# Kernel tuning notes

Hardware: AMD Instinct MI355X
Metric: run time of the kernel (lower is better)

The kernel has to match this reference:

```python
import math
import jax
import jax.numpy as jnp
from jax import lax

D_MODEL = 2048
BATCH = 4
SEQ = 4096
DEPTH = 2

GRID_W = 64
CTX_LEN = 256
BRANCH_W = D_MODEL // 2
N_BRANCH = 3
MLA_NOPE = 128
MLA_ROPE = 64
MLA_V = 128
MLA_HEADS = BRANCH_W // MLA_V
MLA_Q_LORA = 512
MLA_KV_LORA = 512
ROPE_THETA = 10000.0
Q_BLOCK = 128
RWKV_HEAD = 64
RWKV_HEADS = BRANCH_W // RWKV_HEAD
RWKV_W = BRANCH_W
RWKV_DECAY_LORA = 64
RWKV_A_LORA = 64
RWKV_GATE_LORA = 160
RWKV_CONV = 3
RWKV_GN_EPS = 64e-5
L2_EPS = 1e-12
S5_WIDTH = BRANCH_W
S5_GROUP = 16
S5_GROUPS = S5_WIDTH // S5_GROUP
S5_STATE = 64
S5_DT_MIN = 1e-3
S5_DT_MAX = 1e-1
D_FF = 4 * D_MODEL
NORM_EPS = 1e-6
IN_SPLITS = (MLA_Q_LORA, MLA_KV_LORA, MLA_ROPE,
             RWKV_W, RWKV_W, RWKV_W,
             RWKV_DECAY_LORA, RWKV_DECAY_LORA, RWKV_A_LORA, RWKV_A_LORA, RWKV_GATE_LORA,
             S5_WIDTH, N_BRANCH * D_MODEL)
N_IN = sum(IN_SPLITS)


def rms_norm(x, g, eps=NORM_EPS):
    xf = x.astype(jnp.float32)
    y = xf * lax.rsqrt(jnp.mean(xf * xf, axis=-1, keepdims=True) + eps)
    return (y * g.astype(jnp.float32)).astype(x.dtype)


def modulate(h, shift, scale):
    return h * (1.0 + scale) + shift


def split_cols(z):
    out, start = [], 0
    for n in IN_SPLITS:
        out.append(z[..., start:start + n])
        start += n
    return out


def axial_rope_tables(rows, dtype):
    row = jnp.repeat(jnp.arange(rows, dtype=jnp.float32), GRID_W)
    col = jnp.tile(jnp.arange(GRID_W, dtype=jnp.float32), rows)
    n_freq = MLA_ROPE // 4
    inv = ROPE_THETA ** (-jnp.arange(n_freq, dtype=jnp.float32) / n_freq)
    ang = jnp.concatenate([row[:, None] * inv, col[:, None] * inv], axis=-1)
    return jnp.cos(ang).astype(dtype), jnp.sin(ang).astype(dtype)


def apply_rope(x, cos, sin):
    cos = cos[None, :, None, :]
    sin = sin[None, :, None, :]
    x1, x2 = jnp.split(x, 2, axis=-1)
    return jnp.concatenate([x1 * cos - x2 * sin, x1 * sin + x2 * cos], axis=-1)


def mla_queries(cq, q_lora_g, w_uq, qn_nope_g, qn_rope_g, rope):
    b, t, _ = cq.shape
    q = (rms_norm(cq, q_lora_g) @ w_uq).reshape(b, t, MLA_HEADS, MLA_NOPE + MLA_ROPE)
    q_nope = rms_norm(q[..., :MLA_NOPE], qn_nope_g)
    q_rope = rms_norm(q[..., MLA_NOPE:], qn_rope_g)
    if rope is not None:
        q_rope = apply_rope(q_rope, rope[0], rope[1])
    return jnp.concatenate([q_nope, q_rope], axis=-1)


def mla_keys_values(ckv, kr, kv_lora_g, w_ukv, kn_nope_g, kn_rope_g, rope):
    b, t, _ = ckv.shape
    kv = (rms_norm(ckv, kv_lora_g) @ w_ukv).reshape(b, t, MLA_HEADS, MLA_NOPE + MLA_V)
    k_nope = rms_norm(kv[..., :MLA_NOPE], kn_nope_g)
    k_rope = rms_norm(kr, kn_rope_g)[:, :, None, :]
    if rope is not None:
        k_rope = apply_rope(k_rope, rope[0], rope[1])
    k = jnp.concatenate([k_nope, jnp.broadcast_to(k_rope, (b, t, MLA_HEADS, MLA_ROPE))], axis=-1)
    return k, kv[..., MLA_NOPE:]


def softmax_attend(q, k, v):
    s = jnp.einsum('bqhd,bkhd->bhqk', q, k).astype(jnp.float32) * (1.0 / math.sqrt(q.shape[-1]))
    p = jax.nn.softmax(s, axis=-1).astype(v.dtype)
    return jnp.einsum('bhqk,bkhd->bqhd', p, v)


def blocked_attend(q, k, v):
    b, t, h, d = q.shape
    nb = t // Q_BLOCK
    qb = q.reshape(b, nb, Q_BLOCK, h, d).transpose(1, 0, 2, 3, 4)
    o = lax.map(lambda qi: softmax_attend(qi, k, v), qb)
    return o.transpose(1, 0, 2, 3, 4).reshape(b, t, h * v.shape[-1])


def centred_dwconv(x, w):
    return lax.conv_general_dilated(x, w[:, None, :].astype(x.dtype), window_strides=(1,), padding='SAME',
                                    dimension_numbers=('NWC', 'WIO', 'NWC'), feature_group_count=x.shape[-1])


def rwkv7_scan(r, decay, k, v, kk, a, s0, reverse, readout):
    f32 = jnp.float32
    xs = [jnp.swapaxes(z, 0, 1).astype(f32) for z in (r, decay, k, v, kk, a)]

    def step(S, inp):
        r_t, w_t, k_t, v_t, kk_t, a_t = inp
        sa = jnp.einsum('bhij,bhj->bhi', S, -kk_t)
        S = (S * w_t[:, :, None, :] + sa[..., None] * (kk_t * a_t)[:, :, None, :]
             + v_t[..., None] * k_t[:, :, None, :])
        y = jnp.einsum('bhij,bhj->bhi', S, r_t) if readout else None
        return S, y

    s, ys = lax.scan(step, s0, xs, reverse=reverse)
    return (jnp.swapaxes(ys, 0, 1) if readout else None), s


def rwkv_branch(r, k, v, wd, ad, gd, conv_w, w0, w2, a0, a2, g2, k_k, k_a, r_k, ln_g, ln_b, s0, readout):
    b, t, _ = r.shape
    heads = lambda z: z.reshape(b, t, RWKV_HEADS, RWKV_HEAD)
    r, k, v = jnp.split(centred_dwconv(jnp.concatenate([r, k, v], axis=-1), conv_w), 3, axis=-1)
    kk = heads(k * k_k).astype(jnp.float32)
    kk = kk * lax.rsqrt(jnp.sum(kk * kk, axis=-1, keepdims=True) + L2_EPS)
    ys, states, k_reps = [], [], []
    for d in range(2):
        w_log = -jax.nn.softplus(-(w0[d] + jnp.tanh(wd[d]) @ w2[d])) - 0.5
        decay = jnp.exp(-jnp.exp(w_log))
        a = jax.nn.sigmoid(a0[d] + ad[d] @ a2[d])
        k_rep = heads(k * (1.0 + (a - 1.0) * k_a))
        y, s = rwkv7_scan(heads(r), heads(decay), k_rep, heads(v), kk, heads(a), s0[d], d == 1, readout)
        ys.append(y)
        states.append(s)
        k_reps.append(k_rep)
    if not readout:
        return None, states
    y = ys[0] + ys[1]
    mu = jnp.mean(y, axis=-1, keepdims=True)
    var = jnp.mean(jnp.square(y - mu), axis=-1, keepdims=True)
    yn = ((y - mu) * lax.rsqrt(var + RWKV_GN_EPS)).reshape(b, t, RWKV_W) * ln_g + ln_b
    k_bonus = 0.5 * (k_reps[0] + k_reps[1])
    bonus = (jnp.sum(heads(r) * k_bonus * r_k, axis=-1, keepdims=True) * heads(v)).reshape(b, t, RWKV_W)
    out = (yn + bonus) * (jax.nn.sigmoid(gd) @ g2)
    return out.astype(r.dtype), states


def s5_discretise(lam_re, lam_im, log_dt, b_re, b_im):
    f32 = jnp.float32
    lam_re, lam_im, b_re, b_im = (z.astype(f32) for z in (lam_re, lam_im, b_re, b_im))
    dt = jnp.exp(log_dt.astype(f32))[:, None]
    mag = jnp.exp(lam_re * dt)
    a_re = mag * jnp.cos(lam_im * dt)
    a_im = mag * jnp.sin(lam_im * dt)
    den = lam_re * lam_re + lam_im * lam_im
    q_re = ((a_re - 1.0) * lam_re + a_im * lam_im) / den
    q_im = (a_im * lam_re - (a_re - 1.0) * lam_im) / den
    bb_re = q_re[..., None] * b_re - q_im[..., None] * b_im
    bb_im = q_re[..., None] * b_im + q_im[..., None] * b_re
    return a_re, a_im, bb_re, bb_im


def complex_linear_combine(e1, e2):
    a1r, a1i, b1r, b1i = e1
    a2r, a2i, b2r, b2i = e2
    return (a2r * a1r - a2i * a1i, a2r * a1i + a2i * a1r,
            a2r * b1r - a2i * b1i + b2r, a2r * b1i + a2i * b1r + b2i)


def s5_states(u, a_re, a_im, bb_re, bb_im, h0, reverse):
    bu_re = jnp.einsum('gpi,tbgi->tbgp', bb_re, u)
    bu_im = jnp.einsum('gpi,tbgi->tbgp', bb_im, u)
    if h0 is not None:
        h0_re, h0_im = h0
        first = -1 if reverse else 0
        bu_re = bu_re.at[first].add(a_re * h0_re - a_im * h0_im)
        bu_im = bu_im.at[first].add(a_re * h0_im + a_im * h0_re)
    t = u.shape[0]
    a_re_t = jnp.broadcast_to(a_re, (t, 1) + a_re.shape)
    a_im_t = jnp.broadcast_to(a_im, (t, 1) + a_im.shape)
    _, _, h_re, h_im = lax.associative_scan(complex_linear_combine, (a_re_t, a_im_t, bu_re, bu_im),
                                            reverse=reverse, axis=0)
    return h_re, h_im


def s5_branch(u, lam_re, lam_im, log_dt, b_re, b_im, c_re, c_im, d_skip, glu_w, glu_b, h0, readout):
    b, t, _ = u.shape
    f32 = jnp.float32
    ut = jnp.swapaxes(u, 0, 1).astype(f32).reshape(t, b, S5_GROUPS, S5_GROUP)
    ys, finals = [], []
    for d in range(2):
        rev = d == 1
        a_re, a_im, bb_re, bb_im = s5_discretise(lam_re[d], lam_im[d], log_dt[d], b_re[d], b_im[d])
        h_re, h_im = s5_states(ut, a_re, a_im, bb_re, bb_im, None if h0 is None else h0[d], rev)
        fin = 0 if rev else -1
        finals.append((h_re[fin], h_im[fin]))
        if readout:
            ys.append(jnp.einsum('gip,tbgp->tbgi', c_re[d].astype(f32), h_re)
                      - jnp.einsum('gip,tbgp->tbgi', c_im[d].astype(f32), h_im))
    if not readout:
        return None, finals
    y = jnp.swapaxes(ys[0] + ys[1], 0, 1).reshape(b, t, S5_WIDTH) + d_skip * u.astype(f32)
    z = jax.nn.gelu(y)
    out = z * jax.nn.sigmoid(z @ glu_w.astype(f32) + glu_b)
    return out.astype(u.dtype), finals


def gated_merge(gate_logits, branches, w_branch, w_out):
    b, t, _ = gate_logits.shape
    gates = jax.nn.sigmoid(gate_logits).reshape(b, t, N_BRANCH, D_MODEL)
    proj = jnp.einsum('btnc,ncd->btnd', jnp.stack(branches, axis=2), w_branch)
    return jnp.einsum('btnd,btnd->btd', gates, proj) @ w_out


def sq_relu_mlp(h, w1, w2):
    return jnp.square(jax.nn.relu(h @ w1)) @ w2


def setup_inputs(seed: int = 0) -> dict:
    key = jax.random.key(seed)
    ks = iter(jax.random.split(key, 48))
    f32 = jnp.float32
    L, D = DEPTH, D_MODEL

    def nrm(shape, scale):
        return scale * jax.random.normal(next(ks), shape, f32)

    def gain(shape):
        return 1.0 + nrm(shape, 0.02)

    n_frac = jnp.arange(RWKV_W, dtype=f32) / (RWKV_W - 1)
# ... rest of the reference not shown
```

## Files before the change

kernel.hip:

```cpp
#include <hip/hip_runtime.h>
#include <hip/hip_cooperative_groups.h>
#include <stdint.h>
#include <cstdio>
namespace cg = cooperative_groups;

#ifndef MULTI_LAUNCH
#define MULTI_LAUNCH 0
#endif

typedef unsigned short bf16;
using bf16x8 = __attribute__((ext_vector_type(8))) short;
using f32x4 = __attribute__((ext_vector_type(4))) float;
using f32x16 = __attribute__((ext_vector_type(16))) float;

#define DEV __device__ __forceinline__
constexpr int NT = 512, NW = 8;

constexpr int DM = 2048, ML = 16384, MC = 1024, MT = 17408, NIN = 11744, DFF = 8192, NKEY = 4352;
constexpr int C_CQ = 0, C_CKV = 512, C_KR = 1024, C_R = 1088, C_WD = 4160, C_AD = 4288, C_GD = 4416, C_U = 4576, C_GATE = 5600;

constexpr size_t OW_IN = 0;
constexpr size_t OW_UQ = OW_IN + (size_t)NIN * 2048;
constexpr size_t OW_UKV = OW_UQ + 1536 * 512;
constexpr size_t OW_W2 = OW_UKV + 2048 * 512;
constexpr size_t OW_A2 = OW_W2 + 2 * 1024 * 64;
constexpr size_t OW_G2 = OW_A2 + 2 * 1024 * 64;
constexpr size_t OW_GLU = OW_G2 + 1024 * 192;
constexpr size_t OW_BR = OW_GLU + 1024 * 1024;
constexpr size_t OW_OUT = OW_BR + (size_t)3 * 2048 * 1024;
constexpr size_t OW_M1 = OW_OUT + (size_t)2048 * 2048;
constexpr size_t OW_M2 = OW_M1 + (size_t)8192 * 2048;
constexpr size_t OW_END = OW_M2 + (size_t)8192 * 2048;

constexpr size_t SZ1K = (size_t)MT * 1024 * 2;
constexpr size_t B_WB = 0;
constexpr size_t B_HB = B_WB + OW_END * 2;
constexpr size_t B_ZB = B_HB + (size_t)MT * 2048 * 2;
constexpr size_t B_QB = B_ZB + (size_t)MT * NIN * 2;
constexpr size_t B_KN = B_QB + (size_t)MT * 1536 * 2;
constexpr size_t B_VT = B_KN + SZ1K;
constexpr size_t B_KR = B_VT + SZ1K;
constexpr size_t B_AF = B_KR + (size_t)MT * 64 * 2;
constexpr size_t B_AB = B_AF + SZ1K;
constexpr size_t B_GB = B_AB + SZ1K;
constexpr size_t B_SY = B_GB + SZ1K;
constexpr size_t B_XC = B_SY + SZ1K;
constexpr size_t B_MOD = B_XC + (size_t)MC * 2048 * 4;
constexpr size_t B_CNT = B_MOD + (size_t)2 * 5 * 12288 * 4;
constexpr size_t B_FLG = B_CNT + 256;
constexpr size_t B_END = B_FLG + 4096;

struct Params {
  const float* in[42];
  float* out;
  char* ws;
};

typedef __attribute__((ext_vector_type(2))) __bf16 hbf2;
DEV bf16 f2bf(float f) {
  __bf16 h = (__bf16)f;
  return *(unsigned short*)&h;
}
DEV float bf2f(bf16 h) { return __uint_as_float(((uint32_t)h) << 16); }
DEV uint32_t pack2(float a, float b) {
  hbf2 v;
  v[0] = (__bf16)a;
  v[1] = (__bf16)b;
  return *(uint32_t*)&v;
}
DEV float wsum(float v) {
#pragma unroll
  for (int o = 32; o > 0; o >>= 1) v += __shfl_xor(v, o);
  return v;
}
DEV float dpp_xor1(float v) {
  int i = __float_as_int(v);
  return __int_as_float(__builtin_amdgcn_update_dpp(0, i, 0xB1, 0xF, 0xF, true));
}
DEV float dpp_xor2(float v) {
  int i = __float_as_int(v);
  return __int_as_float(__builtin_amdgcn_update_dpp(0, i, 0x4E, 0xF, 0xF, true));
}
DEV float sigmoidf_(float x) { return __builtin_amdgcn_rcpf(1.f + __expf(-x)); }

DEV void phase_mod(int tidv, int bidv, const Params& p, char* smem) {
  float* s_in = (float*)smem;
  float* red = s_in + 5 * 2048;
  float* mod = (float*)(p.ws + B_MOD);
  for (int i = tidv; i < 5 * 2048; i += NT) {
    int r = i >> 11, k = i & 2047;
    float v = r < 4 ? p.in[1][r * 2048 + k] : p.in[3][k];
    s_in[i] = v / (1.f + expf(-v));
  }
  __syncthreads();
  int kg = tidv >> 6, c = tidv & 63;
  for (int task = bidv; task < 2 * 192; task += gridDim.x) {
    int l = task / 192, n = (task % 192) * 64 + c;
    const float* w = p.in[4] + (size_t)l * 2048 * 12288 + n;
    float a0 = 0, a1 = 0, a2 = 0, a3 = 0, a4 = 0;
    int kb = kg * 256;
#pragma unroll 8
    for (int k = 0; k < 256; k++) {
      float wv = w[(size_t)(kb + k) * 12288];
      a0 += s_in[kb + k] * wv;
      a1 += s_in[2048 + kb + k] * wv;
      a2 += s_in[4096 + kb + k] * wv;
      a3 += s_in[6144 + kb + k] * wv;
      a4 += s_in[8192 + kb + k] * wv;
    }
    red[(kg * 5 + 0) * 64 + c] = a0;
    red[(kg * 5 + 1) * 64 + c] = a1;
    red[(kg * 5 + 2) * 64 + c] = a2;
    red[(kg * 5 + 3) * 64 + c] = a3;
    red[(kg * 5 + 4) * 64 + c] = a4;
    __syncthreads();
    if (kg == 0) {
      float bias = p.in[5][l * 12288 + n];
#pragma unroll
      for (int r = 0; r < 5; r++) {
        float v = 0.f;
#pragma unroll
        for (int g = 0; g < 8; g++) v += red[(g * 5 + r) * 64 + c];
        mod[(size_t)(l * 5 + r) * 12288 + n] = v + bias;
      }
    }
    __syncthreads();
  }
}

DEV void convT(int tidv, int bidv, const float* __restrict__ src, bf16* __restrict__ dst, int K, int N, const float* __restrict__ gain, char* smem, int dK = 0) {
  if (dK == 0) dK = K;
  float* t = (float*)smem;
  int tk = (K + 63) >> 6, tn = (N + 63) >> 6;
  for (int tile = bidv; tile < tk * tn; tile += gridDim.x) {
    int k0 = (tile / tn) * 64, n0 = (tile % tn) * 64;
    __syncthreads();
#pragma unroll 4
    for (int i = 0; i < 8; i++) {
      int kk = i * 8 + (tidv >> 6), nn = tidv & 63;
      float v = 0.f;
      if (k0 + kk < K && n0 + nn < N) {
        v = src[(size_t)(k0 + kk) * N + n0 + nn];
        if (gain) v *= gain[k0 + kk];
      }
      t[kk * 65 + nn] = v;
    }
    __syncthreads();
    {
      int c = tidv;
      int nn = c >> 3, kc = c & 7;
      if (n0 + nn < N && k0 + kc * 8 < dK) {
        uint4 o;
        o.x = pack2(t[(kc * 8 + 0) * 65 + nn], t[(kc * 8 + 1) * 65 + nn]);
        o.y = pack2(t[(kc * 8 + 2) * 65 + nn], t[(kc * 8 + 3) * 65 + nn]);
        o.z = pack2(t[(kc * 8 + 4) * 65 + nn], t[(kc * 8 + 5) * 65 + nn]);
        o.w = pack2(t[(kc * 8 + 6) * 65 + nn], t[(kc * 8 + 7) * 65 + nn]);
        *(uint4*)(dst + (size_t)(n0 + nn) * dK + k0 + kc * 8) = o;
      }
    }
  }
}

DEV void phase_convw(int tidv, int bidv, const Params& p, int l, char* smem) {
  bf16* wb = (bf16*)(p.ws + B_WB);
  convT(tidv, bidv, p.in[8] + (size_t)l * 2048 * NIN, wb + OW_IN, 2048, NIN, nullptr, smem);
  convT(tidv, bidv, p.in[40] + (size_t)l * 2048 * 8192, wb + OW_M1, 2048, 8192, nullptr, smem);
  convT(tidv, bidv, p.in[41] + (size_t)l * 8192 * 2048, wb + OW_M2, 8192, 2048, nullptr, smem);
  for (int n = 0; n < 3; n++)
    convT(tidv, bidv, p.in[38] + (size_t)(l * 3 + n) * 1024 * 2048, wb + OW_BR + (size_t)n * 2048 * 1024, 1024, 2048, nullptr, smem);
  convT(tidv, bidv, p.in[39] + (size_t)l * 2048 * 2048, wb + OW_OUT, 2048, 2048, nullptr, smem);
  convT(tidv, bidv, p.in[11] + (size_t)l * 512 * 1536, wb + OW_UQ, 512, 1536, p.in[9] + l * 512, smem);
  convT(tidv, bidv, p.in[12] + (size_t)l * 512 * 2048, wb + OW_UKV, 512, 2048, p.in[10] + l * 512, smem);
  convT(tidv, bidv, p.in[36] + (size_t)l * 1024 * 1024, wb + OW_GLU, 1024, 1024, nullptr, smem);
  for (int d = 0; d < 2; d++) {
    convT(tidv, bidv, p.in[19] + (size_t)(l * 2 + d) * 64 * 1024, wb + OW_W2 + (size_t)d * 65536, 64, 1024, nullptr, smem);
    convT(tidv, bidv, p.in[21] + (size_t)(l * 2 + d) * 64 * 1024, wb + OW_A2 + (size_t)d * 65536, 64, 1024, nullptr, smem);
  }
  convT(tidv, bidv, p.in[22] + (size_t)l * 160 * 1024, wb + OW_G2, 160, 1024, nullptr, smem, 192);
}

DEV void phase_norm(int tidv, int bidv, const float* xlat, const float* xctx, const float* g, const float* mod, int shOff, int scOff, bf16* H, int nrows) {
  int wave = tidv >> 6, lane = tidv & 63;
  for (int row = bidv * NW + wave; row < nrows; row += gridDim.x * NW) {
    const float* x = row < ML ? xlat + (size_t)row * 2048 : xctx + (size_t)(row - ML) * 2048;
    int b = row < ML ? (row >> 12) : 4;
    const float* sh = mod + b * 12288 + shOff;
    const float* sc = mod + b * 12288 + scOff;
    float4 v[8];
    float ss = 0.f;
#pragma unroll
    for (int i = 0; i < 8; i++) {
      v[i] = *(const float4*)(x + i * 256 + lane * 4);
      ss += v[i].x * v[i].x + v[i].y * v[i].y + v[i].z * v[i].z + v[i].w * v[i].w;
    }
    ss = wsum(ss);
    float rinv = rsqrtf(ss * (1.f / 2048.f) + 1e-6f);
#pragma unroll
    for (int i = 0; i < 8; i++) {
      int c = i * 256 + lane * 4;
      float4 g4 = *(const float4*)(g + c), s4 = *(const float4*)(sc + c), h4 = *(const float4*)(sh + c);
      float y0 = v[i].x * rinv * g4.x * (1.f + s4.x) + h4.x;
      float y1 = v[i].y * rinv * g4.y * (1.f + s4.y) + h4.y;
      float y2 = v[i].z * rinv * g4.z * (1.f + s4.z) + h4.z;
      float y3 = v[i].w * rinv * g4.w * (1.f + s4.w) + h4.w;
      uint2 o;
      o.x = pack2(y0, y1);
      o.y = pack2(y2, y3);
      *(uint2*)(H + (size_t)row * 2048 + c) = o;
    }
  }
}

constexpr int LDT = 72;
constexpr int GA_BYTES = 256 * LDT * 2;
constexpr int GSTAGE = 512 * LDT * 2;
constexpr int SM_RINV = 2 * GSTAGE;
constexpr int SM_ITEM = SM_RINV + 1024;
constexpr int LDS_BYTES = SM_ITEM + 16;
DEV float sumsq8(uint4 r) {
  float s = 0.f, x;
  x = bf2f((bf16)(r.x & 0xffff)); s += x * x; x = bf2f((bf16)(r.x >> 16)); s += x * x;
  x = bf2f((bf16)(r.y & 0xffff)); s += x * x; x = bf2f((bf16)(r.y >> 16)); s += x * x;
  x = bf2f((bf16)(r.z & 0xffff)); s += x * x; x = bf2f((bf16)(r.z >> 16)); s += x * x;
  x = bf2f((bf16)(r.w & 0xffff)); s += x * x; x = bf2f((bf16)(r.w >> 16)); s += x * x;
  return s;
}

template <bool ROWNORM>
DEV void gemm_mainloop(int tidv, int bidv, const bf16* __restrict__ A, int lda, bool amap, const bf16* __restrict__ Bt, int K, int N, int m0, int n0,
                       char* smem, f32x16 (&acc)[4][2]) {
  float* srinv = (float*)(smem + SM_RINV);
  const int tid = tidv, lane = tid & 63, wave = tid >> 6;
  const int wm = wave >> 2, wn = wave & 3;
  const int lr = tid >> 3, kc = tid & 7;
// ... 252 lines not shown
          int row = m0 + r, col = n0 + half * 128 + ch * 4;
          int b = row < ML ? (row >> 12) : 4;
          float4 g = *(const float4*)(mod + b * 12288 + GOFF + col);
          const float* xi;
          if constexpr (MODE == G_OUT) xi = row < ML ? xin_lat + (size_t)row * 2048 : xin_ctx + (size_t)(row - ML) * 2048;
          else xi = row < ML ? xout_lat + (size_t)row * 2048 : xout_ctx + (size_t)(row - ML) * 2048;
          float* xo = row < ML ? xout_lat + (size_t)row * 2048 : xout_ctx + (size_t)(row - ML) * 2048;
          float4 x = *(const float4*)(xi + col);
          f32x4 v = *(const f32x4*)(tilef + (size_t)r * 132 + ch * 4);
          x.x += g.x * v[0]; x.y += g.y * v[1]; x.z += g.z * v[2]; x.w += g.w * v[3];
          *(float4*)(xo + col) = x;
        }
        __syncthreads();
      }
    }
    if constexpr (MODE == G_MG0 || MODE == G_MG1 || MODE == G_MG2) {
      constexpr int nb = MODE - G_MG0;
      bf16* MG = (bf16*)(ws + B_HB);
      __syncthreads();
#pragma unroll 2
      for (int it = 0; it < 16; it++) {
        int c = it * NT + tidv;
        int r = c >> 5, ch = c & 31;
        int col = n0 + ch * 8;
        uint4 pv = *(const uint4*)(smem + ((size_t)r * 264 + ch * 8) * 2);
        uint4 gv = *(const uint4*)(Z + (size_t)(m0 + r) * NIN + C_GATE + nb * 2048 + col);
        f32x4 p0 = unpack4(uint2{pv.x, pv.y}), p1 = unpack4(uint2{pv.z, pv.w});
        f32x4 g0 = unpack4(uint2{gv.x, gv.y}), g1 = unpack4(uint2{gv.z, gv.w});
        f32x4 o0 = g0 * p0, o1 = g1 * p1;
        if constexpr (nb > 0) {
          uint4 qv = *(const uint4*)(MG + (size_t)(m0 + r) * 2048 + col);
          o0 += unpack4(uint2{qv.x, qv.y});
          o1 += unpack4(uint2{qv.z, qv.w});
        }
        uint2 a = pack4(o0), b = pack4(o1);
        *(uint4*)(MG + (size_t)(m0 + r) * 2048 + col) = uint4{a.x, a.y, b.x, b.y};
      }
    }
    if constexpr (MODE == G_IN || MODE == G_GLU || MODE == G_M1) {
      bf16* dst;
      int ld;
      if constexpr (MODE == G_IN || MODE == G_GLU) { dst = Z; ld = NIN; }
      else { dst = Z; ld = DFF; }
      __syncthreads();
#pragma unroll 4
      for (int it = 0; it < 16; it++) {
        int c = it * NT + tidv;
        int r = c >> 5, ch = c & 31;
        int col = n0 + ch * 8;
        if (col < N) *(uint4*)(dst + (size_t)(m0 + r) * ld + col) = *(const uint4*)(smem + ((size_t)r * 264 + ch * 8) * 2);
      }
    }
  }
}

DEV void phase_mla_post(int tidv, int bidv, const Params& p, int l) {
  char* ws = p.ws;
  const float* qng = p.in[13] + l * 128;
  const float* qrg = p.in[14] + l * 64;
  const float* kng = p.in[15] + l * 128;
  const float* krg = p.in[16] + l * 64;
  bf16* QB = (bf16*)(ws + B_QB);
  bf16* KN = (bf16*)(ws + B_KN);
  bf16* KR = (bf16*)(ws + B_KR);
  const bf16* Z = (const bf16*)(ws + B_ZB);
  const int wave = tidv >> 6, lane = tidv & 63;
  const float QS = 1.4426950408889634f * 0.07216878364870322f;
  const int idx = lane & 31;
  const float inv = powf(10000.f, -(float)(idx & 15) / 16.f);
  const float gq0 = qng[2 * lane], gq1 = qng[2 * lane + 1], gk0 = kng[2 * lane], gk1 = kng[2 * lane + 1];
  const float gqr = qrg[lane], gkr = krg[lane];
  for (int row = bidv * NW + wave; row < MT; row += gridDim.x * NW) {
    bool lat = row < ML;
    int t = row & 4095;
    float pos = (idx < 16) ? (float)(t >> 6) : (float)(t & 63);
    float ang = pos * inv;
    float cs = 1.f, sn = 0.f;
    if (lat) { cs = cosf(ang); sn = sinf(ang); }
#pragma unroll 1
    for (int h = 0; h < 8; h++) {
      bf16* q = QB + (size_t)row * 1536 + h * 192;
      uint32_t u = *(const uint32_t*)(q + 2 * lane);
      float x0 = bf2f((bf16)(u & 0xffff)), x1 = bf2f((bf16)(u >> 16));
      float ss = wsum(x0 * x0 + x1 * x1);
      float rinv = rsqrtf(ss * (1.f / 128.f) + 1e-6f) * QS;
      *(uint32_t*)(q + 2 * lane) = pack2(x0 * rinv * gq0, x1 * rinv * gq1);
      float xr = bf2f(q[128 + lane]);
      float ss2 = wsum(xr * xr);
      float y = xr * rsqrtf(ss2 * (1.f / 64.f) + 1e-6f) * gqr;
      float yp = __shfl_xor(y, 32);
      float o = lane < 32 ? (y * cs - yp * sn) : (yp * sn + y * cs);
      q[128 + lane] = f2bf(o * QS);
      bf16* k = KN + (size_t)row * 1024 + h * 128;
      uint32_t uk = *(const uint32_t*)(k + 2 * lane);
      float k0 = bf2f((bf16)(uk & 0xffff)), k1 = bf2f((bf16)(uk >> 16));
      float ssk = wsum(k0 * k0 + k1 * k1);
      float rk = rsqrtf(ssk * (1.f / 128.f) + 1e-6f);
      *(uint32_t*)(k + 2 * lane) = pack2(k0 * rk * gk0, k1 * rk * gk1);
    }
    {
      float xr = bf2f(Z[(size_t)row * NIN + C_KR + lane]);
      float ss2 = wsum(xr * xr);
      float y = xr * rsqrtf(ss2 * (1.f / 64.f) + 1e-6f) * gkr;
      float yp = __shfl_xor(y, 32);
      float o = lane < 32 ? (y * cs - yp * sn) : (yp * sn + y * cs);
      KR[(size_t)row * 64 + lane] = f2bf(o);
    }
  }
}

DEV void step_row(int s, int d, int b, int& row, int& tau, int& len) {
  if (s < 256) { tau = d ? 255 - s : s; len = 256; row = ML + b * 256 + tau; }
  else { int q = s - 256; tau = d ? 4095 - q : q; len = 4096; row = b * 4096 + tau; }
}

struct RwPre { bf16 r0, r1, r2, k0, k1, k2, v0, v1, v2, a, e; };

DEV void rwkv_fetch(RwPre& q, const bf16* Z, const bf16* AD, const bf16* ED, int s, int d, int b, int ch) {
  int row, tau, len;
  step_row(s, d, b, row, tau, len);
  const bf16* z = Z + (size_t)row * NIN + C_R + ch;
  q.r1 = z[0]; q.k1 = z[1024]; q.v1 = z[2048];
  q.r0 = 0; q.k0 = 0; q.v0 = 0; q.r2 = 0; q.k2 = 0; q.v2 = 0;
  if (tau > 0) { const bf16* zm = z - NIN; q.r0 = zm[0]; q.k0 = zm[1024]; q.v0 = zm[2048]; }
  if (tau < len - 1) { const bf16* zp = z + NIN; q.r2 = zp[0]; q.k2 = zp[1024]; q.v2 = zp[2048]; }
  q.a = AD[(size_t)row * 1024 + ch];
  q.e = ED[(size_t)row * 1024 + ch];
}

typedef float f2v __attribute__((ext_vector_type(2)));
DEV float dpp_hmirror(float v) {
  int i = __float_as_int(v);
  return __int_as_float(__builtin_amdgcn_update_dpp(0, i, 0x141, 0xF, 0xF, true));
}
DEV f2v lo2(float4 v) { return f2v{v.x, v.y}; }
DEV f2v hi2(float4 v) { return f2v{v.z, v.w}; }

DEV void rwkv_scan(int tidv, int bidv, const Params& p, int l, int chain, char* smem, int dry) {
  char* ws = p.ws;
  float* op = (float*)smem;
  float* vb = op + 16 * 320;
  float* yb = vb + 16 * 64;
  const int tid = tidv, wave = tid >> 6, lane = tid & 63;
  const int d = chain & 1, h = (chain >> 1) & 15, b = chain >> 5;
  const int ch = h * 64 + lane;
  const float* cw = p.in[17] + (size_t)l * 3 * 3072;
  const float cr0 = cw[ch], cr1 = cw[3072 + ch], cr2 = cw[6144 + ch];
  const float ck0 = cw[1024 + ch], ck1 = cw[3072 + 1024 + ch], ck2 = cw[6144 + 1024 + ch];
  const float cv0 = cw[2048 + ch], cv1 = cw[3072 + 2048 + ch], cv2 = cw[6144 + 2048 + ch];
  const float kkc = p.in[23][l * 1024 + ch], kac = p.in[24][l * 1024 + ch];
  const bf16* Z = (const bf16*)(ws + B_ZB);
  bf16* ED = (bf16*)(ws + B_HB + (size_t)d * SZ1K);
  const bf16* AD = (const bf16*)(ws + (d ? B_AB : B_AF));
  f2v S0 = {0.f, 0.f}, S1 = {0.f, 0.f}, S2 = {0.f, 0.f}, S3 = {0.f, 0.f};
  const int ri = lane >> 3, jo = lane & 7, irow = wave * 8 + ri;
  RwPre pre[2];
#pragma unroll
  for (int si = 0; si < 2; si++) rwkv_fetch(pre[si], Z, AD, ED, wave * 2 + si, d, b, ch);
  for (int chunk = 0; chunk < 272; chunk++) {
#pragma unroll
    for (int si = 0; si < 2; si++) {
      int t = wave * 2 + si;
      const RwPre& q = pre[si];
      float rr = cr0 * bf2f(q.r0) + cr1 * bf2f(q.r1) + cr2 * bf2f(q.r2);
      float kk_ = ck0 * bf2f(q.k0) + ck1 * bf2f(q.k1) + ck2 * bf2f(q.k2);
      float vv = cv0 * bf2f(q.v0) + cv1 * bf2f(q.v1) + cv2 * bf2f(q.v2);
      float kkv = kk_ * kkc;
      float ssq = wsum(kkv * kkv);
      float kn = kkv * rsqrtf(ssq + 1e-12f);
      float a = bf2f(q.a);
      float w = __expf(-bf2f(q.e));
      float krep = kk_ * (1.f + (a - 1.f) * kac);
      float* o = op + t * 320;
      o[lane] = w;
      o[64 + lane] = kn * a;
      o[128 + lane] = krep;
      o[192 + lane] = -kn;
      o[256 + lane] = rr;
      vb[t * 64 + lane] = vv;
    }
    __syncthreads();
    if (chunk + 1 < 272) {
#pragma unroll
      for (int si = 0; si < 2; si++) rwkv_fetch(pre[si], Z, AD, ED, (chunk + 1) * 16 + wave * 2 + si, d, b, ch);
    }
    {
      const float4* o4 = (const float4*)(op + jo * 8);
      float4 n0 = o4[48], n1 = o4[49];
#pragma unroll 4
      for (int t = 0; t < 16; t++) {
        const float4* ot = o4 + t * 80;
        const float4 w0 = ot[0], w1 = ot[1];
        const float4 a0 = ot[16], a1 = ot[17];
        const float4 k0 = ot[32], k1 = ot[33];
        const float4 r0 = ot[64], r1 = ot[65];
        const float vi = vb[t * 64 + irow];
        const int tn = t < 15 ? t + 1 : 15;
        const float4* on = o4 + tn * 80;
        const float4 m0 = on[48], m1 = on[49];
        f2v sv = S0 * lo2(n0) + S1 * hi2(n0) + (S2 * lo2(n1) + S3 * hi2(n1));
        float sa = sv.x + sv.y;
        sa += dpp_xor1(sa);
        sa += dpp_xor2(sa);
        sa += dpp_hmirror(sa);
        const f2v sa2 = {sa, sa}, vi2 = {vi, vi};
        S0 = S0 * lo2(w0) + sa2 * lo2(a0) + vi2 * lo2(k0);
        S1 = S1 * hi2(w0) + sa2 * hi2(a0) + vi2 * hi2(k0);
        S2 = S2 * lo2(w1) + sa2 * lo2(a1) + vi2 * lo2(k1);
        S3 = S3 * hi2(w1) + sa2 * hi2(a1) + vi2 * hi2(k1);
        f2v yv = S0 * lo2(r0) + S1 * hi2(r0) + (S2 * lo2(r1) + S3 * hi2(r1));
        yb[(t * 64 + irow) * 8 + jo] = yv.x + yv.y;
        n0 = m0; n1 = m1;
      }
    }
    __syncthreads();
#pragma unroll
    for (int it = 0; it < 2; it++) {
      int idx = it * NT + tid;
      int t = idx >> 6, i = idx & 63;
      int row, tau, len;
      step_row(chunk * 16 + t, d, b, row, tau, len);
      size_t off = (size_t)row * 1024 + h * 64 + i;
      bf16* yd = dry ? (bf16*)(ws + B_END) + (off & 0x3fffff) : ED + off;
      const float4 ya = *(const float4*)(yb + (t * 64 + i) * 8), yc = *(const float4*)(yb + (t * 64 + i) * 8 + 4);
      *yd = f2bf(((ya.x + ya.y) + (ya.z + ya.w)) + ((yc.x + yc.y) + (yc.z + yc.w)));
    }
  }
}

DEV void s5_scan(int tidv, int bidv, const Params& p, int l, int chain, char* smemw, int dry) {
  char* ws = p.ws;
  const int lane = tidv & 63;
  const int d = chain & 1, g = (chain >> 1) & 63, b = chain >> 7;
  float* ub = (float*)smemw;
  float* hb = ub + 256;
  const size_t pg = (size_t)(l * 2 + d) * 64 + g;
  const float lre = p.in[28][pg * 64 + lane], lim = p.in[29][pg * 64 + lane];
  const float dt = expf(p.in[30][pg]);
  const float mag = expf(lre * dt);
  const float are = mag * cosf(lim * dt), aim = mag * sinf(lim * dt);
  const float den = lre * lre + lim * lim;
  const float qre = ((are - 1.f) * lre + aim * lim) / den;
  const float qim = (aim * lre - (are - 1.f) * lim) / den;
  float bbre[16], bbim[16];
  {
    const float* br = p.in[31] + (pg * 64 + lane) * 16;
    const float* bi = p.in[32] + (pg * 64 + lane) * 16;
#pragma unroll
    for (int i = 0; i < 16; i++) {
      float x = br[i], y = bi[i];
      bbre[i] = qre * x - qim * y;
      bbim[i] = qre * y + qim * x;
    }
  }
  bf16x8 cfr[4];
  {
    const int i = lane & 15, quad = lane >> 4;
    const float* cre = p.in[33] + (pg * 16 + i) * 64;
    const float* cim = p.in[34] + (pg * 16 + i) * 64;
#pragma unroll
    for (int ks = 0; ks < 4; ks++)
#pragma unroll
      for (int j = 0; j < 8; j++) {
        int k = ks * 32 + quad * 8 + j;
        float c = ks < 2 ? cre[k] : -cim[k - 64];
        cfr[ks][j] = (short)f2bf(c);
      }
  }
  float hre = 0.f, him = 0.f;
  const bf16* Z = (const bf16*)(ws + B_ZB);
  const int tt = lane >> 2, i0 = (lane & 3) * 4;
  uint2 unext;
  {
    int row, tau, len;
    step_row(tt, d, b, row, tau, len);
    unext = *(const uint2*)(Z + (size_t)row * NIN + C_U + g * 16 + i0);
  }
  for (int chunk = 0; chunk < 272; chunk++) {
    {
      uint2 u = unext;
      float4 f;
      f.x = bf2f((bf16)(u.x & 0xffff)); f.y = bf2f((bf16)(u.x >> 16));
      f.z = bf2f((bf16)(u.y & 0xffff)); f.w = bf2f((bf16)(u.y >> 16));
      *(float4*)(ub + tt * 16 + i0) = f;
    }
    __syncthreads();
    if (chunk + 1 < 272) {
      int row, tau, len;
      step_row((chunk + 1) * 16 + tt, d, b, row, tau, len);
      unext = *(const uint2*)(Z + (size_t)row * NIN + C_U + g * 16 + i0);
    }
#pragma unroll 2
    for (int t = 0; t < 16; t++) {
      const float* u = ub + t * 16;
      float br0 = 0.f, bi0 = 0.f;
#pragma unroll
      for (int i = 0; i < 16; i++) { float uv = u[i]; br0 += bbre[i] * uv; bi0 += bbim[i] * uv; }
      float nr = are * hre - aim * him + br0;
      float ni = are * him + aim * hre + bi0;
      hre = nr; him = ni;
      hb[t * 132 + lane] = hre;
      hb[t * 132 + 64 + lane] = him;
    }
    __syncthreads();
    {
      f32x4 yacc = {0.f, 0.f, 0.f, 0.f};
      const float* hr = hb + (lane & 15) * 132 + (lane >> 4) * 8;
#pragma unroll
      for (int ks = 0; ks < 4; ks++) {
        float4 x0 = *(const float4*)(hr + ks * 32), x1 = *(const float4*)(hr + ks * 32 + 4);
        union { bf16x8 v; uint32_t u[4]; } af;
        af.u[0] = pack2(x0.x, x0.y); af.u[1] = pack2(x0.z, x0.w);
        af.u[2] = pack2(x1.x, x1.y); af.u[3] = pack2(x1.z, x1.w);
        yacc = __builtin_amdgcn_mfma_f32_16x16x32_bf16(af.v, cfr[ks], yacc, 0, 0, 0);
      }
      const int ii = lane & 15;
#pragma unroll
      for (int r = 0; r < 4; r++) {
        int row, tau, len;
        step_row(chunk * 16 + (lane >> 4) * 4 + r, d, b, row, tau, len);
        bf16* dst = d == 0 ? (bf16*)(ws + B_SY) + (size_t)row * 1024 + g * 16 + ii : (bf16*)(ws + B_ZB) + (size_t)row * NIN + g * 16 + ii;
        if (dry) dst = (bf16*)(ws + B_END) + ((((size_t)row * 1024 + g * 16 + ii)) & 0x3fffff);
        *dst = f2bf(yacc[r]);
      }
    }
    __syncthreads();
  }
}

DEV int perm23(int r) { return (r & 0x13) | ((r & 4) << 1) | ((r & 8) >> 1); }

DEV void attn_item(int tidv, int bidv, const Params& p, int item, bool ctxq, char* smem, int dry) {
  char* ws = p.ws;
  bf16* sK = (bf16*)smem;
  bf16* sV = sK + 64 * 200;
  const int tid = tidv, wave = tid >> 6, lane = tid & 63;
  const int r = lane & 31, hf = lane >> 5;
  int b, hd, qt;
  if (!ctxq) { b = item >> 7; hd = (item >> 4) & 7; qt = item & 15; }
  else { b = item >> 3; hd = item & 7; qt = 0; }
  const int qrow0 = ctxq ? ML + b * 256 : b * 4096 + qt * 256;
  const int kt0 = ctxq ? 64 : 0, kt1 = 68;
  bf16* QB = (bf16*)(ws + B_QB);
  const bf16* KN = (const bf16*)(ws + B_KN);
  const bf16* KR = (const bf16*)(ws + B_KR);
  const bf16* VT = (const bf16*)(ws + B_VT);
  bf16x8 qf[12];
  {
    const bf16* qp = QB + (size_t)(qrow0 + wave * 32 + r) * 1536 + hd * 192 + hf * 8;
#pragma unroll
    for (int kk = 0; kk < 12; kk++) qf[kk] = *(const bf16x8*)(qp + kk * 16);
  }
  f32x16 oacc[4];
#pragma unroll
  for (int i = 0; i < 4; i++)
#pragma unroll
    for (int e = 0; e < 16; e++) oacc[i][e] = 0.f;
  float mrun = -1e30f, lrun = 0.f;
  const int pr = perm23(r);
  for (int kt = kt0; kt < kt1; kt++) {
    __syncthreads();
    const int key0 = kt * 64;
    const int rowbase = key0 < 4096 ? b * 4096 + key0 : ML + b * 256 + (key0 - 4096);
    {
      const char* bk = (const char*)(KN + (size_t)rowbase * 1024 + hd * 128);
      const char* br = (const char*)(KR + (size_t)rowbase * 64);
      const char* bv = (const char*)(VT + ((size_t)((b * 8 + hd) * 128)) * NKEY + key0);
      const uint32_t vo_n = (uint32_t)((tid >> 4) * 2048 + (tid & 15) * 16);
      const uint32_t lo_n = (uint32_t)((tid >> 4) * 400 + (tid & 15) * 16);
      const uint32_t vo_r = (uint32_t)((tid >> 3) * 128 + (tid & 7) * 16);
      const uint32_t lo_r = (uint32_t)((tid >> 3) * 400 + 256 + (tid & 7) * 16);
      const uint32_t vo_v = (uint32_t)((tid >> 3) * (NKEY * 2) + (tid & 7) * 16);
      const uint32_t lo_v = (uint32_t)((tid >> 3) * 144 + (tid & 7) * 16);
      uint4 t0 = *(const uint4*)(bk + vo_n);
      uint4 t1 = *(const uint4*)(bk + 32 * 2048 + vo_n);
      uint4 t4 = *(const uint4*)(br + vo_r);
      uint4 u0 = *(const uint4*)(bv + vo_v);
      uint4 u1 = *(const uint4*)(bv + (size_t)64 * NKEY * 2 + vo_v);
      *(uint4*)((char*)sK + lo_n) = t0;
      *(uint4*)((char*)sK + 32 * 400 + lo_n) = t1;
      *(uint4*)((char*)sK + lo_r) = t4;
      *(uint4*)((char*)sV + lo_v) = u0;
      *(uint4*)((char*)sV + 64 * 144 + lo_v) = u1;
    }
    __syncthreads();
    f32x16 sacc[2];
#pragma unroll
    for (int m = 0; m < 2; m++) {
#pragma unroll
      for (int e = 0; e < 16; e++) sacc[m][e] = 0.f;
      const bf16* kp = sK + (m * 32 + pr) * 200 + hf * 8;
#pragma unroll
      for (int kk = 0; kk < 12; kk++) {
        bf16x8 kf = *(const bf16x8*)(kp + kk * 16);
        sacc[m] = __builtin_amdgcn_mfma_f32_32x32x16_bf16(kf, qf[kk], sacc[m], 0, 0, 0);
        if ((kk & 3) == 3) __builtin_amdgcn_sched_barrier(0);
      }
      __builtin_amdgcn_sched_barrier(0);
    }
    float tmax = sacc[0][0];
#pragma unroll
    for (int e = 1; e < 16; e++) tmax = fmaxf(tmax, sacc[0][e]);
#pragma unroll
    for (int e = 0; e < 16; e++) tmax = fmaxf(tmax, sacc[1][e]);
    tmax = fmaxf(tmax, __shfl_xor(tmax, 32));
    float mnew = fmaxf(mrun, tmax);
    float alpha = __builtin_amdgcn_exp2f(mrun - mnew);
    mrun = mnew;
    float psum = 0.f;
#pragma unroll
    for (int m = 0; m < 2; m++)
#pragma unroll
      for (int e = 0; e < 16; e++) { float pv = __builtin_amdgcn_exp2f(sacc[m][e] - mnew); sacc[m][e] = pv; psum += pv; }
    lrun = lrun * alpha + psum;
#pragma unroll
    for (int i = 0; i < 4; i++)
#pragma unroll
      for (int e = 0; e < 16; e++) oacc[i][e] *= alpha;
#pragma unroll
    for (int s = 0; s < 4; s++) {
      const int m = s >> 1, s2 = s & 1;
      bf16x8 pf;
#pragma unroll
      for (int j = 0; j < 8; j++) pf[j] = (short)f2bf(sacc[m][8 * s2 + j]);
#pragma unroll
      for (int i = 0; i < 4; i++) {
        bf16x8 vf = *(const bf16x8*)(sV + (i * 32 + r) * 72 + m * 32 + s2 * 16 + hf * 8);
        oacc[i] = __builtin_amdgcn_mfma_f32_32x32x16_bf16(vf, pf, oacc[i], 0, 0, 0);
      }
      __builtin_amdgcn_sched_barrier(0);
    }
  }
  lrun += __shfl_xor(lrun, 32);
  const float inv = 1.f / lrun;
  bf16* op = QB + (size_t)(qrow0 + wave * 32 + r) * 1536 + hd * 192;
  if (dry) op = (bf16*)(ws + B_END) + ((((size_t)(qrow0 + wave * 32 + r) * 1536 + hd * 192)) & 0x3ffff8);
#pragma unroll
  for (int i = 0; i < 4; i++)
#pragma unroll
    for (int g = 0; g < 4; g++) {
      uint2 o;
      o.x = pack2(oacc[i][4 * g] * inv, oacc[i][4 * g + 1] * inv);
      o.y = pack2(oacc[i][4 * g + 2] * inv, oacc[i][4 * g + 3] * inv);
      *(uint2*)(op + 32 * i + 8 * g + 4 * hf) = o;
    }
}

DEV void phase_mixers(int tidv, int bidv, const Params& p, int l, char* smem, int dry) {
  int* s_item = (int*)(smem + SM_ITEM);
#ifdef PROBE_PARTS
  const int parts = dry ? PROBE_PARTS : 7;
#else
  const int parts = 7;
#endif
  for (int task = bidv; task < 192; task += gridDim.x) {
    if (task < 128 && !(parts & 1)) continue;
    if (task >= 128 && !(parts & 2)) continue;
    if (task < 128) rwkv_scan(tidv, bidv, p, l, task, smem, dry);
    else s5_scan(tidv, bidv, p, l, (task - 128) * 8 + (tidv >> 6), smem + (tidv >> 6) * 9472, dry);
  }
  const int nlat = 512, ntot = (parts & 4) ? ((l == 0) ? 544 : 512) : 0;
  int* cnt = (int*)(p.ws + B_CNT) + l + 2 * dry;
#if !defined(MIX_ONLY) || MIX_ONLY == 2
  while (true) {
    __syncthreads();
    if (tidv == 0) *s_item = atomicAdd(cnt, 1);
    __syncthreads();
    int item = *s_item;
    if (item >= ntot) break;
    if (item < nlat) attn_item(tidv, bidv, p, item, false, smem, dry);
    else attn_item(tidv, bidv, p, item - nlat, true, smem, dry);
  }
#endif
}

DEV float gelu_tanh(float x) {
  float u = 0.7978845608028654f * (x + 0.044715f * x * x * x);
  return 0.5f * x * (1.f + tanhf(u));
}

DEV void phase_post(int tidv, int bidv, const Params& p, int l, int M) {
  char* ws = p.ws;
  const bf16* Z = (const bf16*)(ws + B_ZB);
  const int wave = tidv >> 6, lane = tidv & 63;
  const float* cw = p.in[17] + (size_t)l * 3 * 3072;
  const bf16* YF = (const bf16*)(ws + B_HB);
  const bf16* YB = (const bf16*)(ws + B_HB + SZ1K);
  const bf16* AF = (const bf16*)(ws + B_AF);
  const bf16* AB = (const bf16*)(ws + B_AB);
  bf16* GB = (bf16*)(ws + B_GB);
  const int nitem = M * 16;
  for (int it = bidv * NW + wave; it < nitem; it += gridDim.x * NW) {
    int row = it >> 4, h = it & 15;
    int ch = h * 64 + lane;
    int tau, len;
    if (row < ML) { tau = row & 4095; len = 4096; } else { tau = (row - ML) & 255; len = 256; }
    size_t o = (size_t)row * 1024 + ch;
    float y = bf2f(YF[o]) + bf2f(YB[o]);
    float mu = wsum(y) * (1.f / 64.f);
    float dv = y - mu;
    float var = wsum(dv * dv) * (1.f / 64.f);
    float yn = dv * rsqrtf(var + 64e-5f) * p.in[26][l * 1024 + ch] + p.in[27][l * 1024 + ch];
    const bf16* z = Z + (size_t)row * NIN + C_R + ch;
    float r1 = bf2f(z[0]), k1 = bf2f(z[1024]), v1 = bf2f(z[2048]);
    float r0 = 0.f, k0 = 0.f, v0 = 0.f, r2 = 0.f, k2 = 0.f, v2 = 0.f;
    if (tau > 0) { const bf16* zm = z - NIN; r0 = bf2f(zm[0]); k0 = bf2f(zm[1024]); v0 = bf2f(zm[2048]); }
    if (tau < len - 1) { const bf16* zp = z + NIN; r2 = bf2f(zp[0]); k2 = bf2f(zp[1024]); v2 = bf2f(zp[2048]); }
    float rr = cw[ch] * r0 + cw[3072 + ch] * r1 + cw[6144 + ch] * r2;
    float kk = cw[1024 + ch] * k0 + cw[3072 + 1024 + ch] * k1 + cw[6144 + 1024 + ch] * k2;
    float vv = cw[2048 + ch] * v0 + cw[3072 + 2048 + ch] * v1 + cw[6144 + 2048 + ch] * v2;
    float am = 0.5f * (bf2f(AF[o]) + bf2f(AB[o]));
    float kbon = kk * (1.f + (am - 1.f) * p.in[24][l * 1024 + ch]);
    float s = wsum(rr * kbon * p.in[25][l * 1024 + ch]);
    float outv = (yn + s * vv) * bf2f(GB[o]);
    GB[o] = f2bf(outv);
  }
  bf16* SY = (bf16*)(ws + B_SY);
  const float* dsk = p.in[35] + l * 1024;
  const int n4 = M * 256;
  for (int i = bidv * NT + tidv; i < n4; i += gridDim.x * NT) {
    int row = i >> 8, c = (i & 255) * 4;
    uint2 a = *(const uint2*)(SY + (size_t)row * 1024 + c);
    uint2 bq = *(const uint2*)(Z + (size_t)row * NIN + c);
    uint2 u = *(const uint2*)(Z + (size_t)row * NIN + C_U + c);
    float4 dd = *(const float4*)(dsk + c);
    float y0 = bf2f((bf16)(a.x & 0xffff)) + bf2f((bf16)(bq.x & 0xffff)) + dd.x * bf2f((bf16)(u.x & 0xffff));
    float y1 = bf2f((bf16)(a.x >> 16)) + bf2f((bf16)(bq.x >> 16)) + dd.y * bf2f((bf16)(u.x >> 16));
    float y2 = bf2f((bf16)(a.y & 0xffff)) + bf2f((bf16)(bq.y & 0xffff)) + dd.z * bf2f((bf16)(u.y & 0xffff));
    float y3 = bf2f((bf16)(a.y >> 16)) + bf2f((bf16)(bq.y >> 16)) + dd.w * bf2f((bf16)(u.y >> 16));
    uint2 o;
    o.x = pack2(gelu_tanh(y0), gelu_tanh(y1));
    o.y = pack2(gelu_tanh(y2), gelu_tanh(y3));
    *(uint2*)(SY + (size_t)row * 1024 + c) = o;
  }
}

constexpr int NPH = 25;

DEV void run_phase(int tidv, int bidv, const Params& p, int ph, char* smem, int dry) {
  char* ws = p.ws;
#ifndef ONLY_S
  if (ph == 0) {
    if (bidv == 0 && tidv < 4) ((int*)(ws + B_CNT))[tidv] = 0;
    phase_mod(tidv, bidv, p, smem);
    phase_convw(tidv, bidv, p, 0, smem);
    return;
  }
#endif
  const int l = (ph - 1) / 12, s = (ph - 1) % 12;
#ifdef ONLY_S
  if (s != ONLY_S) return;
#endif
  const bf16* wb = (const bf16*)(ws + B_WB);
  const float* mod = (const float*)(ws + B_MOD) + (size_t)l * 5 * 12288;
  float* XC = (float*)(ws + B_XC);
  const float* xin_lat = l == 0 ? p.in[0] : p.out;
  const float* xin_ctx = l == 0 ? p.in[2] : XC;
  bf16* HB = (bf16*)(ws + B_HB);
  bf16* Z = (bf16*)(ws + B_ZB);
  bf16* H2 = (bf16*)(ws + B_KN);
  const int Mpost = l == 0 ? MT : ML;
  switch (s) {
    case 0:
      if (l == 1) phase_convw(tidv, bidv, p, 1, smem);
      phase_norm(tidv, bidv, xin_lat, xin_ctx, p.in[6] + l * 2048, mod, 0, 2048, HB, MT);
      break;
    case 1:
      run_gemm<G_IN>(tidv, bidv, p, l, smem, HB, 2048, wb + OW_IN, 2048, NIN, MT, 0, nullptr, nullptr, nullptr, nullptr);
      break;
    case 2:
#if !defined(PH2_ONLY) || PH2_ONLY == 0
      run_gemm<G_UKV>(tidv, bidv, p, l, smem, Z + C_CKV, NIN, wb + OW_UKV, 512, 2048, MT, 0, nullptr, nullptr, nullptr, nullptr);
#endif
#if !defined(PH2_ONLY) || PH2_ONLY == 1
      run_gemm<G_UQ>(tidv, bidv, p, l, smem, Z + C_CQ, NIN, wb + OW_UQ, 512, 1536, MT, 0, nullptr, nullptr, nullptr, nullptr);
#endif
#if !defined(PH2_ONLY) || PH2_ONLY == 2
      run_gemm<G_G2>(tidv, bidv, p, l, smem, Z + C_GD, NIN, wb + OW_G2, 192, 1024, MT, 0, nullptr, nullptr, nullptr, nullptr);
#endif
#if !defined(PH2_ONLY) || PH2_ONLY == 3
      for (int d = 0; d < 2; d++) {
        run_gemm<G_W2>(tidv, bidv, p, l, smem, Z + C_WD + 64 * d, NIN, wb + OW_W2 + (size_t)d * 65536, 64, 1024, MT, d, nullptr, nullptr, nullptr, nullptr);
        run_gemm<G_A2>(tidv, bidv, p, l, smem, Z + C_AD + 64 * d, NIN, wb + OW_A2 + (size_t)d * 65536, 64, 1024, MT, d, nullptr, nullptr, nullptr, nullptr);
      }
#endif
// ... 73 lines not shown
```

Before: 11.66 ms.

## Split RWKV state columns across 16 lanes and prefetch attention K/V tiles

The RWKV scan now spreads each state row across 16 lanes, each holding 4 columns for two rows, where before it used 8 lanes holding 8 columns for one row. This halves the per-lane LDS vector reads of the decay, a, k and r operands and issues two independent reductions per step, at the cost of one extra DPP reduction stage and a wider partial-sum buffer. Separately, the attention kernel now issues the next key tile's global loads into registers before computing on the current tile. That software-pipelines global memory latency behind the MFMA work but raises register pressure.

```diff
diff --git a/kernel.hip b/kernel.hip
--- a/kernel.hip
+++ b/kernel.hip
@@ -80,6 +80,10 @@
 DEV float dpp_xor2(float v) {
   int i = __float_as_int(v);
   return __int_as_float(__builtin_amdgcn_update_dpp(0, i, 0x4E, 0xF, 0xF, true));
+}
+DEV float dpp_rmirror(float v) {
+  int i = __float_as_int(v);
+  return __int_as_float(__builtin_amdgcn_update_dpp(0, i, 0x140, 0xF, 0xF, true));
 }
 DEV float sigmoidf_(float x) { return __builtin_amdgcn_rcpf(1.f + __expf(-x)); }
 
@@ -638,8 +642,8 @@
   const bf16* Z = (const bf16*)(ws + B_ZB);
   bf16* ED = (bf16*)(ws + B_HB + (size_t)d * SZ1K);
   const bf16* AD = (const bf16*)(ws + (d ? B_AB : B_AF));
-  f2v S0 = {0.f, 0.f}, S1 = {0.f, 0.f}, S2 = {0.f, 0.f}, S3 = {0.f, 0.f};
-  const int ri = lane >> 3, jo = lane & 7, irow = wave * 8 + ri;
+  f2v A0 = {0.f, 0.f}, A1 = {0.f, 0.f}, B0 = {0.f, 0.f}, B1 = {0.f, 0.f};
+  const int ri = lane >> 4, jo = lane & 15, rA = wave * 8 + ri, rB = rA + 4;
   RwPre pre[2];
 #pragma unroll
   for (int si = 0; si < 2; si++) rwkv_fetch(pre[si], Z, AD, ED, wave * 2 + si, d, b, ch);
@@ -671,32 +675,32 @@
       for (int si = 0; si < 2; si++) rwkv_fetch(pre[si], Z, AD, ED, (chunk + 1) * 16 + wave * 2 + si, d, b, ch);
     }
     {
-      const float4* o4 = (const float4*)(op + jo * 8);
-      float4 n0 = o4[48], n1 = o4[49];
+      const float4* o4 = (const float4*)op + jo;
+      float4 nn = o4[48];
 #pragma unroll 4
       for (int t = 0; t < 16; t++) {
         const float4* ot = o4 + t * 80;
-        const float4 w0 = ot[0], w1 = ot[1];
-        const float4 a0 = ot[16], a1 = ot[17];
-        const float4 k0 = ot[32], k1 = ot[33];
-        const float4 r0 = ot[64], r1 = ot[65];
-        const float vi = vb[t * 64 + irow];
+        const float4 w = ot[0], a = ot[16], k = ot[32], r = ot[64];
+        const float viA = vb[t * 64 + rA], viB = vb[t * 64 + rB];
         const int tn = t < 15 ? t + 1 : 15;
-        const float4* on = o4 + tn * 80;
-        const float4 m0 = on[48], m1 = on[49];
-        f2v sv = S0 * lo2(n0) + S1 * hi2(n0) + (S2 * lo2(n1) + S3 * hi2(n1));
-        float sa = sv.x + sv.y;
-        sa += dpp_xor1(sa);
-        sa += dpp_xor2(sa);
-        sa += dpp_hmirror(sa);
-        const f2v sa2 = {sa, sa}, vi2 = {vi, vi};
-        S0 = S0 * lo2(w0) + sa2 * lo2(a0) + vi2 * lo2(k0);
-        S1 = S1 * hi2(w0) + sa2 * hi2(a0) + vi2 * hi2(k0);
-        S2 = S2 * lo2(w1) + sa2 * lo2(a1) + vi2 * lo2(k1);
-        S3 = S3 * hi2(w1) + sa2 * hi2(a1) + vi2 * hi2(k1);
-        f2v yv = S0 * lo2(r0) + S1 * hi2(r0) + (S2 * lo2(r1) + S3 * hi2(r1));
-        yb[(t * 64 + irow) * 8 + jo] = yv.x + yv.y;
-        n0 = m0; n1 = m1;
+        const float4 mm = o4[tn * 80 + 48];
+        f2v svA = A0 * lo2(nn) + A1 * hi2(nn);
+        f2v svB = B0 * lo2(nn) + B1 * hi2(nn);
+        float saA = svA.x + svA.y, saB = svB.x + svB.y;
+        saA += dpp_xor1(saA); saB += dpp_xor1(saB);
+        saA += dpp_xor2(saA); saB += dpp_xor2(saB);
+        saA += dpp_hmirror(saA); saB += dpp_hmirror(saB);
+        saA += dpp_rmirror(saA); saB += dpp_rmirror(saB);
+        const f2v sA2 = {saA, saA}, vA2 = {viA, viA}, sB2 = {saB, saB}, vB2 = {viB, viB};
+        A0 = A0 * lo2(w) + sA2 * lo2(a) + vA2 * lo2(k);
+        B0 = B0 * lo2(w) + sB2 * lo2(a) + vB2 * lo2(k);
+        A1 = A1 * hi2(w) + sA2 * hi2(a) + vA2 * hi2(k);
+        B1 = B1 * hi2(w) + sB2 * hi2(a) + vB2 * hi2(k);
+        f2v yvA = A0 * lo2(r) + A1 * hi2(r);
+        f2v yvB = B0 * lo2(r) + B1 * hi2(r);
+        yb[(t * 64 + rA) * 16 + jo] = yvA.x + yvA.y;
+        yb[(t * 64 + rB) * 16 + jo] = yvB.x + yvB.y;
+        nn = mm;
       }
     }
     __syncthreads();
@@ -708,8 +712,9 @@
       step_row(chunk * 16 + t, d, b, row, tau, len);
       size_t off = (size_t)row * 1024 + h * 64 + i;
       bf16* yd = dry ? (bf16*)(ws + B_END) + (off & 0x3fffff) : ED + off;
-      const float4 ya = *(const float4*)(yb + (t * 64 + i) * 8), yc = *(const float4*)(yb + (t * 64 + i) * 8 + 4);
-      *yd = f2bf(((ya.x + ya.y) + (ya.z + ya.w)) + ((yc.x + yc.y) + (yc.z + yc.w)));
+      const float4* yp = (const float4*)(yb + (t * 64 + i) * 16);
+      const float4 ya = yp[0], yc = yp[1], ye = yp[2], yg = yp[3];
+      *yd = f2bf((((ya.x + ya.y) + (ya.z + ya.w)) + ((yc.x + yc.y) + (yc.z + yc.w))) + (((ye.x + ye.y) + (ye.z + ye.w)) + ((yg.x + yg.y) + (yg.z + yg.w))));
     }
   }
 }
@@ -844,32 +849,36 @@
     for (int e = 0; e < 16; e++) oacc[i][e] = 0.f;
   float mrun = -1e30f, lrun = 0.f;
   const int pr = perm23(r);
+  const uint32_t vo_n = (uint32_t)((tid >> 4) * 2048 + (tid & 15) * 16);
+  const uint32_t lo_n = (uint32_t)((tid >> 4) * 400 + (tid & 15) * 16);
+  const uint32_t vo_r = (uint32_t)((tid >> 3) * 128 + (tid & 7) * 16);
+  const uint32_t lo_r = (uint32_t)((tid >> 3) * 400 + 256 + (tid & 7) * 16);
+  const uint32_t vo_v = (uint32_t)((tid >> 3) * (NKEY * 2) + (tid & 7) * 16);
+  const uint32_t lo_v = (uint32_t)((tid >> 3) * 144 + (tid & 7) * 16);
+  uint4 t0, t1, t4, u0, u1;
+#define ATT_LOAD(KT)                                                                                   \
+  {                                                                                                    \
+    const int key0_ = (KT) * 64;                                                                       \
+    const int rowbase_ = key0_ < 4096 ? b * 4096 + key0_ : ML + b * 256 + (key0_ - 4096);               \
+    const char* bk = (const char*)(KN + (size_t)rowbase_ * 1024 + hd * 128);                           \
+    const char* br = (const char*)(KR + (size_t)rowbase_ * 64);                                        \
+    const char* bv = (const char*)(VT + ((size_t)((b * 8 + hd) * 128)) * NKEY + key0_);                \
+    t0 = *(const uint4*)(bk + vo_n);                                                                   \
+    t1 = *(const uint4*)(bk + 32 * 2048 + vo_n);                                                       \
+    t4 = *(const uint4*)(br + vo_r);                                                                   \
+    u0 = *(const uint4*)(bv + vo_v);                                                                   \
+    u1 = *(const uint4*)(bv + (size_t)64 * NKEY * 2 + vo_v);                                           \
+  }
+  ATT_LOAD(kt0)
   for (int kt = kt0; kt < kt1; kt++) {
     __syncthreads();
-    const int key0 = kt * 64;
-    const int rowbase = key0 < 4096 ? b * 4096 + key0 : ML + b * 256 + (key0 - 4096);
-    {
-      const char* bk = (const char*)(KN + (size_t)rowbase * 1024 + hd * 128);
-      const char* br = (const char*)(KR + (size_t)rowbase * 64);
-      const char* bv = (const char*)(VT + ((size_t)((b * 8 + hd) * 128)) * NKEY + key0);
-      const uint32_t vo_n = (uint32_t)((tid >> 4) * 2048 + (tid & 15) * 16);
-      const uint32_t lo_n = (uint32_t)((tid >> 4) * 400 + (tid & 15) * 16);
-      const uint32_t vo_r = (uint32_t)((tid >> 3) * 128 + (tid & 7) * 16);
-      const uint32_t lo_r = (uint32_t)((tid >> 3) * 400 + 256 + (tid & 7) * 16);
-      const uint32_t vo_v = (uint32_t)((tid >> 3) * (NKEY * 2) + (tid & 7) * 16);
-      const uint32_t lo_v = (uint32_t)((tid >> 3) * 144 + (tid & 7) * 16);
-      uint4 t0 = *(const uint4*)(bk + vo_n);
-      uint4 t1 = *(const uint4*)(bk + 32 * 2048 + vo_n);
-      uint4 t4 = *(const uint4*)(br + vo_r);
-      uint4 u0 = *(const uint4*)(bv + vo_v);
-      uint4 u1 = *(const uint4*)(bv + (size_t)64 * NKEY * 2 + vo_v);
-      *(uint4*)((char*)sK + lo_n) = t0;
-      *(uint4*)((char*)sK + 32 * 400 + lo_n) = t1;
-      *(uint4*)((char*)sK + lo_r) = t4;
-      *(uint4*)((char*)sV + lo_v) = u0;
-      *(uint4*)((char*)sV + 64 * 144 + lo_v) = u1;
-    }
-    __syncthreads();
+    *(uint4*)((char*)sK + lo_n) = t0;
+    *(uint4*)((char*)sK + 32 * 400 + lo_n) = t1;
+    *(uint4*)((char*)sK + lo_r) = t4;
+    *(uint4*)((char*)sV + lo_v) = u0;
+    *(uint4*)((char*)sV + 64 * 144 + lo_v) = u1;
+    __syncthreads();
+    ATT_LOAD((kt + 1 < kt1 ? kt + 1 : kt1 - 1))
     f32x16 sacc[2];
 #pragma unroll
     for (int m = 0; m < 2; m++) {
@@ -917,6 +926,7 @@
       __builtin_amdgcn_sched_barrier(0);
     }
   }
+#undef ATT_LOAD
   lrun += __shfl_xor(lrun, 32);
   const float inv = 1.f / lrun;
   bf16* op = QB + (size_t)(qrow0 + wave * 32 + r) * 1536 + hd * 192;
```

New measurement: 11.60 ms. About the same (-0.5%).
